# Optimization experiments

Measured on AMD Instinct MI355X. Metric: run time of the kernel, lower is better.

## Reference

```python
"""Hybrid decoder trunk (Hymba-style parallel head groups) with two causal token mixers.

Each layer is a single mixer sub-layer with DeepNorm post-normalisation and adaLN conditioning:
    shift, scale, gate = split(SiLU(c) @ W_ada + b_ada)
    h   = x * (1 + scale) + shift                           # modulated (already normalised) stream
    P   = h @ W_in  -> [uA | vA | zA | q | k | vB | zB]     # single combined input projection
    yA  = chunked gMLP spatial gating unit (8 groups, 128-position causal chunks)
    yB  = stick-breaking attention (8 heads, strictly causal, 128-query blocks)
    y   = concat(SiLU(zA) * yA, SiLU(zB) * yB) @ W_out       # single output projection
    x   = LayerNorm(alpha * x + gate * y),  alpha = (2*DEPTH)^(1/4)
Inputs: x (BATCH, SEQ, D_MODEL) f32, c (BATCH, D_MODEL) f32, per-layer weights stacked on a DEPTH axis.
Output: (BATCH, SEQ, D_MODEL).
"""
import math
import jax, jax.numpy as jnp
from jax import lax
import numpy as np

D_MODEL = 1024
BATCH = 8
SEQ = 2048
DEPTH = 1

D_MIX = D_MODEL
D_A = D_MIX // 2
D_B = D_MIX - D_A
N_GROUPS_A = 8
GROUP_DIM_A = D_A // N_GROUPS_A
HEAD_DIM = 64
N_HEADS_B = D_B // HEAD_DIM
CHUNK = 128
Q_BLOCK = 128
D_IN_PROJ = 3 * D_A + 4 * D_B
LN_EPS = 1e-5
DEEPNORM_ALPHA = (2.0 * DEPTH) ** 0.25
DEEPNORM_BETA = (8.0 * DEPTH) ** -0.25


def layer_norm(x, g, b):
    xf = x.astype(jnp.float32)
    mu = jnp.mean(xf, axis=-1, keepdims=True)
    var = jnp.mean(jnp.square(xf - mu), axis=-1, keepdims=True)
    y = (xf - mu) * lax.rsqrt(var + LN_EPS) * g.astype(jnp.float32) + b.astype(jnp.float32)
    return y.astype(x.dtype)


def chunked_sgu(u, v, ln_g, ln_b, w_s, b_s):
    """gMLP spatial gating within causal chunks of CHUNK positions.
    u, v: (B, S, D_A) after GELU; w_s: (G, CHUNK, CHUNK); b_s: (G, CHUNK)."""
    bsz, seq, _ = u.shape
    n_chunks = seq // CHUNK
    v = layer_norm(v, ln_g, ln_b)
    v = v.reshape(bsz, n_chunks, CHUNK, N_GROUPS_A, GROUP_DIM_A)
    causal = jnp.tril(jnp.ones((CHUNK, CHUNK), dtype=bool))
    w = jnp.where(causal[None], w_s, 0.0).astype(v.dtype)
    mixed = jnp.einsum('gts,bnsgc->bntgc', w, v) + b_s.T[None, None, :, :, None]
    return u * mixed.reshape(bsz, seq, D_A)


def stick_breaking_attention(q, k, v):
    """Strictly causal stick-breaking attention.
    q, k, v: (B, H, S, Dh). A[t,s] = sigmoid(z_ts) * prod_{s<j<t} (1 - sigmoid(z_tj))."""
    bsz, n_heads, seq, dh = q.shape
    n_blocks = seq // Q_BLOCK
    scale = 1.0 / math.sqrt(dh)
    q_blocks = q.reshape(bsz, n_heads, n_blocks, Q_BLOCK, dh).transpose(2, 0, 1, 3, 4)
    s_pos = jnp.arange(seq)

    def one_block(args):
        qb, blk = args
        z = jnp.einsum('bhtd,bhsd->bhts', qb, k).astype(jnp.float32) * scale
        t_pos = blk * Q_BLOCK + jnp.arange(Q_BLOCK)
        causal = s_pos[None, :] < t_pos[:, None]
        log_beta = jax.nn.log_sigmoid(z)
        log_1m_beta = jnp.where(causal, -jax.nn.softplus(z), 0.0)
        log_stick = lax.cumsum(log_1m_beta, axis=3, reverse=True) - log_1m_beta
        a = jnp.where(causal, jnp.exp(log_beta + log_stick), 0.0).astype(v.dtype)
        return jnp.einsum('bhts,bhsd->bhtd', a, v)

    out = lax.map(one_block, (q_blocks, jnp.arange(n_blocks)))
    return out.transpose(1, 0, 3, 2, 4).reshape(bsz, seq, n_heads * dh)


def setup_inputs(seed: int = 0) -> dict:
    key = jax.random.key(seed)
    ks = jax.random.split(key, 12)
    f32 = jnp.float32
    x = jax.random.normal(ks[0], (BATCH, SEQ, D_MODEL), f32)
    c = jax.random.normal(ks[1], (BATCH, D_MODEL), f32)
    w_ada = jax.random.normal(ks[2], (DEPTH, D_MODEL, 3 * D_MODEL), f32) * (0.5 * D_MODEL ** -0.5)
    b_ada = jax.random.normal(ks[3], (DEPTH, 3 * D_MODEL), f32) * 0.02
    w_in = jax.random.normal(ks[4], (DEPTH, D_MODEL, D_IN_PROJ), f32) * D_MODEL ** -0.5
    sgu_ln_g = 1.0 + 0.05 * jax.random.normal(ks[5], (DEPTH, D_A), f32)
    sgu_ln_b = 0.02 * jax.random.normal(ks[6], (DEPTH, D_A), f32)
    w_spatial = jax.random.normal(ks[7], (DEPTH, N_GROUPS_A, CHUNK, CHUNK), f32) * CHUNK ** -0.5
    b_spatial = 1.0 + 0.1 * jax.random.normal(ks[8], (DEPTH, N_GROUPS_A, CHUNK), f32)
    w_out = jax.random.normal(ks[9], (DEPTH, D_MIX, D_MODEL), f32) * (DEEPNORM_BETA * D_MIX ** -0.5)
    ln_g = 1.0 + 0.05 * jax.random.normal(ks[10], (DEPTH, D_MODEL), f32)
    ln_b = 0.02 * jax.random.normal(ks[11], (DEPTH, D_MODEL), f32)
    return {"x": x, "c": c, "w_ada": w_ada, "b_ada": b_ada, "w_in": w_in,
            "sgu_ln_g": sgu_ln_g, "sgu_ln_b": sgu_ln_b, "w_spatial": w_spatial,
            "b_spatial": b_spatial, "w_out": w_out, "ln_g": ln_g, "ln_b": ln_b}


def reference(x, c, w_ada, b_ada, w_in, sgu_ln_g, sgu_ln_b, w_spatial, b_spatial, w_out, ln_g, ln_b):
    bsz, seq, _ = x.shape
    split_points = np.cumsum([D_A, D_A, D_A, D_B, D_B, D_B])
    silu_c = jax.nn.silu(c)
    for layer in range(DEPTH):
        mod = silu_c @ w_ada[layer] + b_ada[layer]
        shift, scale, gate = jnp.split(mod, 3, axis=-1)
        h = x * (1.0 + scale[:, None, :]) + shift[:, None, :]

        proj = h @ w_in[layer]
        u_a, v_a, z_a, q, k, v_b, z_b = jnp.split(proj, split_points, axis=-1)

        y_a = chunked_sgu(jax.nn.gelu(u_a), jax.nn.gelu(v_a), sgu_ln_g[layer], sgu_ln_b[layer],
                          w_spatial[layer], b_spatial[layer])

        def heads(t):
            return t.reshape(bsz, seq, N_HEADS_B, HEAD_DIM).transpose(0, 2, 1, 3)
        y_b = stick_breaking_attention(heads(q), heads(k), heads(v_b))

        y = jnp.concatenate([jax.nn.silu(z_a) * y_a, jax.nn.silu(z_b) * y_b], axis=-1)
        y = y @ w_out[layer]

        x = layer_norm(DEEPNORM_ALPHA * x + gate[:, None, :] * y, ln_g[layer], ln_b[layer])
    return x
```

## Files before the change

kernel.hip:

```cpp
#include <hip/hip_runtime.h>
#include <hip/hip_cooperative_groups.h>
#include <cstdint>
#include <cstdio>
namespace cg = cooperative_groups;

#ifndef MODE
#define MODE 0
#endif

typedef unsigned short bf16_t;
typedef short bf16x8 __attribute__((ext_vector_type(8)));
typedef _Float16 f16x8 __attribute__((ext_vector_type(8)));
typedef float f32x4 __attribute__((ext_vector_type(4)));
typedef float f32x16 __attribute__((ext_vector_type(16)));
typedef unsigned u32x2 __attribute__((ext_vector_type(2)));
typedef unsigned u32x4 __attribute__((ext_vector_type(4)));

constexpr int D_MODEL = 1024, BATCH = 8, SEQ = 2048, NTOK = BATCH * SEQ;
constexpr int NPROJ = 3584, CHUNK = 128, NGRP = 8, NHEAD = 8;
constexpr int C_U = 0, C_V = 512, C_ZA = 1024, C_Q = 1536, C_K = 2048, C_VB = 2560, C_ZB = 3072;
constexpr float LN_EPS = 1e-5f;
constexpr float ALPHA = 1.189207115002721f;
constexpr float LOG2E = 1.4426950408889634f;
constexpr float QSCALE = 0.125f * LOG2E;
constexpr int NT = 512;
constexpr int LDS_BYTES = 131072 + 16;

__device__ __forceinline__ bf16_t f2bf(float f) { unsigned u = __float_as_uint(f); u += 0x7fffu + ((u >> 16) & 1u); return (bf16_t)(u >> 16); }
__device__ __forceinline__ float bf2f(bf16_t b) { return __uint_as_float(((unsigned)b) << 16); }
__device__ __forceinline__ float bflo(unsigned w) { return __uint_as_float(w << 16); }
__device__ __forceinline__ float bfhi(unsigned w) { return __uint_as_float(w & 0xffff0000u); }
typedef float f32x2_ __attribute__((ext_vector_type(2)));
typedef __bf16 bf16x2_ __attribute__((ext_vector_type(2)));
typedef _Float16 f16x2_ __attribute__((ext_vector_type(2)));
__device__ __forceinline__ unsigned cvt_pk_bf16(float lo, float hi) { f32x2_ v = {lo, hi}; return __builtin_bit_cast(unsigned, __builtin_convertvector(v, bf16x2_)); }
__device__ __forceinline__ unsigned cvt_pk_f16(float lo, float hi) { f32x2_ v = {lo, hi}; return __builtin_bit_cast(unsigned, __builtin_convertvector(v, f16x2_)); }
__device__ __forceinline__ float sigmoidf_(float v) { return __builtin_amdgcn_rcpf(1.0f + __builtin_amdgcn_exp2f(-v * LOG2E)); }
__device__ __forceinline__ float siluf_(float v) { return v * sigmoidf_(v); }
__device__ __forceinline__ float geluf_(float v) { return v * sigmoidf_(1.5957691216057308f * (v + 0.044715f * v * v * v)); }

constexpr size_t OFF_MOD = 0;
constexpr size_t OFF_HB = 1 << 20;
constexpr size_t OFF_WIN = OFF_HB + (size_t)NTOK * D_MODEL * 2;
constexpr size_t OFF_WOUT = OFF_WIN + (size_t)NPROJ * D_MODEL * 2;
constexpr size_t OFF_WSP = OFF_WOUT + (size_t)D_MODEL * D_MODEL * 2;
constexpr size_t OFF_PROJ = OFF_WSP + (size_t)NGRP * CHUNK * CHUNK * 2;
constexpr size_t OFF_Y = OFF_PROJ + (size_t)NTOK * NPROJ * 2;

struct Params {
    const float* x; const float* c; const float* w_ada; const float* b_ada; const float* w_in; const float* sgu_g; const float* sgu_b;
    const float* w_sp; const float* b_sp; const float* w_out; const float* ln_g; const float* ln_b;
    float* out; unsigned char* ws; int phase; int pad;
};


#define XB_TMO      128
#define XB_XCNT(j)  (256  + 64 * (j))
#define XB_XSUB(j)  (1280 + 64 * (j))
#define XB_XGEN(j)  (2304 + 64 * (j))
#define XB_TOP      3328
#define XB_TOPGEN   3392
#define XCD_BAR_WORDS 3456
#define XB_SPIN_CAP (1u << 18)
#define LAS __attribute__((address_space(3)))
__device__ __forceinline__ unsigned xb_ld(unsigned* p)              { return __hip_atomic_load(p, __ATOMIC_RELAXED, __HIP_MEMORY_SCOPE_AGENT); }
__device__ __forceinline__ unsigned xb_add(unsigned* p, unsigned v) { return __hip_atomic_fetch_add(p, v, __ATOMIC_RELAXED, __HIP_MEMORY_SCOPE_AGENT); }
__device__ __forceinline__ unsigned xb_xcc_id() { return (unsigned)__builtin_amdgcn_s_getreg((3 << 11) | 20) & 0xFu; }
#define XB_SPIN(cond, bar) do { unsigned _sp = 0; while (cond) { __builtin_amdgcn_s_sleep(1); \
    if ((++_sp & 255u) == 0u) { if (xb_ld(&(bar)[XB_TMO])) break; if (_sp > XB_SPIN_CAP) { atomicAdd(&(bar)[XB_TMO], 1u); break; } } } } while (0)
struct XcdBarrier { unsigned* bar; unsigned x; volatile LAS unsigned* st; };
__device__ __forceinline__ XcdBarrier xcd_barrier_post(unsigned* bar, volatile LAS unsigned* st) {
    XcdBarrier b; b.bar = bar; b.x = xb_xcc_id(); b.st = st;
    if (threadIdx.x == 0) (void)xb_add(&bar[XB_XCNT(b.x)], 1u);
    return b;
}
__device__ __forceinline__ void xcd_barrier_complete(unsigned* bar, unsigned x, unsigned& nloc, unsigned& nx) {
    const unsigned G = gridDim.x * gridDim.y * gridDim.z;
    unsigned sum, cnt, mine, sp = 0u;
    for (;;) {
        sum = 0u; cnt = 0u; mine = 0u;
#pragma unroll
        for (unsigned j = 0; j < 16; ++j) { const unsigned c = xb_ld(&bar[XB_XCNT(j)]); sum += c; cnt += (c > 0u) ? 1u : 0u; mine = (j == x) ? c : mine; }
        if (sum == G) break;
        __builtin_amdgcn_s_sleep(1);
        if ((++sp & 255u) == 0u) { if (xb_ld(&bar[XB_TMO])) break; if (sp > XB_SPIN_CAP) { atomicAdd(&bar[XB_TMO], 1u); break; } }
    }
    nloc = mine > 0u ? mine : 1u; nx = cnt > 0u ? cnt : 1u;
}
__device__ __forceinline__ void xcd_barrier(const XcdBarrier& b) {
    asm volatile("s_waitcnt vmcnt(0)" ::: "memory");
    __syncthreads();
    if (threadIdx.x == 0) {
        unsigned* bar = b.bar;
        __builtin_amdgcn_s_waitcnt(0);
        unsigned nloc = b.st[0], nx = b.st[1];
        if (nloc == 0u) { xcd_barrier_complete(bar, b.x, nloc, nx); b.st[0] = nloc; b.st[1] = nx; }
        const unsigned old = xb_add(&bar[XB_XSUB(b.x)], 1u);
        const unsigned gen = old / nloc;
        if (old + 1u == (gen + 1u) * nloc) {
            __builtin_amdgcn_fence(__ATOMIC_RELEASE, "agent");
            asm volatile("s_waitcnt vmcnt(0)" ::: "memory");
            const unsigned og = xb_add(&bar[XB_TOP], 1u);
            const unsigned tg = og / nx;
            if (og + 1u == (tg + 1u) * nx) xb_add(&bar[XB_TOPGEN], 1u);
            else XB_SPIN(xb_ld(&bar[XB_TOPGEN]) == tg, bar);
            __builtin_amdgcn_fence(__ATOMIC_ACQUIRE, "agent");
            xb_add(&bar[XB_XGEN(b.x)], 1u);
            asm volatile("s_waitcnt vmcnt(0)" ::: "memory");
        } else {
            XB_SPIN(xb_ld(&bar[XB_XGEN(b.x)]) == gen, bar);
            __builtin_amdgcn_fence(__ATOMIC_ACQUIRE, "agent");
            asm volatile("s_waitcnt vmcnt(0)" ::: "memory");
        }
    }
    __syncthreads();
}
constexpr size_t OFF_BAR = 128 * 1024;

__device__ void p0_prologue(const Params& p, unsigned char* lds) {
    int tid = threadIdx.x; asm volatile("" : "+v"(tid)); const int lane = tid & 63, wave = tid >> 6;
    float* mod = (float*)(p.ws + OFF_MOD);
    float* sc = (float*)lds;
    float* red = (float*)(lds + 32768);
    for (int it = blockIdx.x; it < 96; it += gridDim.x) {
        for (int i = tid; i < 8 * 1024; i += NT) sc[i] = siluf_(p.c[i]);
        __syncthreads();
        const int q = tid & 7, r = tid >> 3; const int c0 = it * 32 + q * 4;
        float acc[8][4];
#pragma unroll
        for (int b = 0; b < 8; ++b) { acc[b][0] = 0.f; acc[b][1] = 0.f; acc[b][2] = 0.f; acc[b][3] = 0.f; }
#pragma unroll 4
        for (int i = 0; i < 16; ++i) { const int k = r + 64 * i; const f32x4 w = *(const f32x4*)(p.w_ada + (size_t)k * 3072 + c0);
#pragma unroll
            for (int b = 0; b < 8; ++b) { const float s = sc[b * 1024 + k]; acc[b][0] += s * w[0]; acc[b][1] += s * w[1]; acc[b][2] += s * w[2]; acc[b][3] += s * w[3]; } }
#pragma unroll
        for (int b = 0; b < 8; ++b)
#pragma unroll
            for (int j = 0; j < 4; ++j) { float v = acc[b][j]; v += __shfl_xor(v, 8); v += __shfl_xor(v, 16); v += __shfl_xor(v, 32); acc[b][j] = v; }
        if (lane < 8) {
#pragma unroll
            for (int b = 0; b < 8; ++b)
#pragma unroll
                for (int j = 0; j < 4; ++j) red[(wave * 8 + q) * 32 + b * 4 + j] = acc[b][j];
        }
        __syncthreads();
        if (tid < 256) { const int b = tid >> 5, col = tid & 31, qq = col >> 2, j = col & 3; float s = 0.f;
#pragma unroll
            for (int w = 0; w < 8; ++w) s += red[(w * 8 + qq) * 32 + b * 4 + j];
            mod[b * 3072 + it * 32 + col] = s + p.b_ada[it * 32 + col]; }
        __syncthreads();
    }
    float* tb = (float*)(lds + 49152);
    for (int tile = blockIdx.x; tile < 896 + 256; tile += gridDim.x) {
        const float* W; bf16_t* Wt; int N, tk, tn;
        if (tile < 896) { W = p.w_in; Wt = (bf16_t*)(p.ws + OFF_WIN); N = NPROJ; tk = tile / 56; tn = tile % 56; }
        else { const int t2 = tile - 896; W = p.w_out; Wt = (bf16_t*)(p.ws + OFF_WOUT); N = D_MODEL; tk = t2 / 16; tn = t2 % 16; }
        const int k0 = tk * 64, n0 = tn * 64;
        { const int n4 = tid & 15, kk = tid >> 4;
#pragma unroll
          for (int i = 0; i < 2; ++i) { const int k = kk + 32 * i; const f32x4 v = *(const f32x4*)(W + (size_t)(k0 + k) * N + n0 + n4 * 4);
              tb[k * 65 + n4 * 4 + 0] = v[0]; tb[k * 65 + n4 * 4 + 1] = v[1]; tb[k * 65 + n4 * 4 + 2] = v[2]; tb[k * 65 + n4 * 4 + 3] = v[3]; } }
        __syncthreads();
        { const int n = tid >> 3, ks = tid & 7; u32x4 o;
          o[0] = cvt_pk_bf16(tb[(ks * 8 + 0) * 65 + n], tb[(ks * 8 + 1) * 65 + n]); o[1] = cvt_pk_bf16(tb[(ks * 8 + 2) * 65 + n], tb[(ks * 8 + 3) * 65 + n]);
          o[2] = cvt_pk_bf16(tb[(ks * 8 + 4) * 65 + n], tb[(ks * 8 + 5) * 65 + n]); o[3] = cvt_pk_bf16(tb[(ks * 8 + 6) * 65 + n], tb[(ks * 8 + 7) * 65 + n]);
          *(u32x4*)(Wt + (size_t)(n0 + n) * D_MODEL + k0 + ks * 8) = o; }
        __syncthreads();
    }
    bf16_t* wsp = (bf16_t*)(p.ws + OFF_WSP);
    for (int i = blockIdx.x * NT + tid; i < NGRP * CHUNK * CHUNK / 8; i += gridDim.x * NT) {
        const int e = i * 8, t = (e >> 7) & 127, s0 = e & 127;
        const f32x4 a = *(const f32x4*)(p.w_sp + e), b = *(const f32x4*)(p.w_sp + e + 4);
        float v[8] = {a[0], a[1], a[2], a[3], b[0], b[1], b[2], b[3]};
#pragma unroll
        for (int j = 0; j < 8; ++j) v[j] = (s0 + j <= t) ? v[j] : 0.f;
        u32x4 o; o[0] = cvt_pk_bf16(v[0], v[1]); o[1] = cvt_pk_bf16(v[2], v[3]); o[2] = cvt_pk_bf16(v[4], v[5]); o[3] = cvt_pk_bf16(v[6], v[7]);
        *(u32x4*)(wsp + e) = o;
    }
}

__device__ void p_hconv(const Params& p) {
    const float* mod = (const float*)(p.ws + OFF_MOD); bf16_t* hb = (bf16_t*)(p.ws + OFF_HB);
    int tid = threadIdx.x; asm volatile("" : "+v"(tid));
    const size_t stride = (size_t)gridDim.x * NT, total = (size_t)NTOK * D_MODEL / 8;
    for (size_t i0 = (size_t)blockIdx.x * NT + tid; i0 < total; i0 += 4 * stride) {
        f32x4 x0[4], x1[4];
#pragma unroll
        for (int u = 0; u < 4; ++u) { const size_t i = i0 + u * stride; if (i < total) { x0[u] = __builtin_nontemporal_load((const f32x4*)(p.x + i * 8)); x1[u] = __builtin_nontemporal_load((const f32x4*)(p.x + i * 8 + 4)); } }
#pragma unroll
        for (int u = 0; u < 4; ++u) { const size_t i = i0 + u * stride; if (i < total) {
            const size_t e = i * 8; const int col = (int)(e & 1023); const int b = (int)(e >> 21);
            const f32x4 sh0 = *(const f32x4*)(mod + b * 3072 + col), sh1 = *(const f32x4*)(mod + b * 3072 + col + 4);
            const f32x4 sc0 = *(const f32x4*)(mod + b * 3072 + 1024 + col), sc1 = *(const f32x4*)(mod + b * 3072 + 1024 + col + 4);
            const f32x4 h0 = x0[u] * (1.0f + sc0) + sh0, h1 = x1[u] * (1.0f + sc1) + sh1;
            u32x4 o; o[0] = cvt_pk_bf16(h0[0], h0[1]); o[1] = cvt_pk_bf16(h0[2], h0[3]); o[2] = cvt_pk_bf16(h1[0], h1[1]); o[3] = cvt_pk_bf16(h1[2], h1[3]);
            *(u32x4*)(hb + e) = o; } }
    }
}

constexpr int BM = 256, BK = 64, HALF = 128, NXCD = 8, WGM = 8, HT = HALF * BK;
__device__ __forceinline__ int lds_byte(int r, int c) { int st = (r >> 4) * 2 + (c >> 5), rr = r & 15, cc = c & 31, ob = rr * 64 + cc * 2; return st * 1024 + (ob ^ (((ob >> 9) & 1) << 5)); }
__device__ __forceinline__ void stage_rc(int b, int& R, int& C) { int st = b / 1024, sb = b % 1024, swz = sb ^ (((sb >> 9) & 1) << 5); R = (st >> 1) * 16 + swz / 64; C = (st & 1) * 32 + (swz % 64) / 2; }

struct TileOrder {
    int nM, nN, nwg, G, c;
    __device__ void init(int M, int N, int G_, int c_) { nM = M / BM; nN = N / BM; nwg = nM * nN; G = G_; c = c_; }
    __device__ bool next(int i, int& pm, int& pn) const {
        const long L = (long)i * G + c; if (L >= nwg) return false;
        int wgid = (int)L; { const int q = nwg / NXCD, r = nwg % NXCD, xcd = wgid % NXCD, off = wgid / NXCD; wgid = (xcd < r ? xcd * (q + 1) : r * (q + 1) + (xcd - r) * q) + off; }
        const int nig = WGM * nN, gid = wgid / nig, fm = gid * WGM, gsz = (nM - fm) < WGM ? (nM - fm) : WGM;
        pm = fm + ((wgid % nig) % gsz); pn = (wgid % nig) / gsz; return true;
    }
};

__device__ __forceinline__ void gemm_tile(const bf16_t* __restrict__ A, const bf16_t* __restrict__ Bt, const int K, const int brow, const int bcol, bf16_t* shm, f32x4 (&acc)[2][2][4][2]) {
#define SA(b, h) (shm + ((b) * 2 + (h)) * HT)
#define SB(b, h) (shm + (4 + (b) * 2 + (h)) * HT)
#define STAGE(P, BASE, br, kt) do { const char* _gb = (const char*)(BASE) + ((size_t)(br) * K + (size_t)(kt) * BK) * 2; \
    for (int _i = 0; _i < 2; ++_i) { int _b = gtx * 16 + _i * 8192; \
      __builtin_amdgcn_global_load_lds((const unsigned*)(_gb + soff[_i]), (__attribute__((address_space(3))) unsigned*)((char*)(P) + _b), 16, 0, 0); } } while (0)
#define LDA(dst, b, h) for (int m = 0; m < 4; ++m) for (int k = 0; k < 2; ++k) \
    dst[m][k] = *reinterpret_cast<const bf16x8*>((char*)SA(b, h) + lds_byte(wr * 64 + m * 16 + fr, k * 32 + fq * 8))
#define LDB(dst, b, h) for (int n = 0; n < 2; ++n) for (int k = 0; k < 2; ++k) \
    dst[n][k] = *reinterpret_cast<const bf16x8*>((char*)SB(b, h) + lds_byte(wc * 32 + n * 16 + fr, k * 32 + fq * 8))
#define MMA(ai, bj, At_, Bt_) do { __builtin_amdgcn_s_setprio(1); \
    for (int m = 0; m < 4; ++m) for (int n = 0; n < 2; ++n) for (int k = 0; k < 2; ++k) \
      acc[ai][bj][m][n] = __builtin_amdgcn_mfma_f32_16x16x32_bf16(Bt_[n][k], At_[m][k], acc[ai][bj][m][n], 0, 0, 0); \
    __builtin_amdgcn_s_setprio(0); } while (0)
#define WAIT_V(n) asm volatile("s_waitcnt vmcnt(" #n ")" ::: "memory")
#define WAIT_L(n) asm volatile("s_waitcnt lgkmcnt(" #n ")" ::: "memory")
#define BAR __builtin_amdgcn_s_barrier()
#define SCHED __builtin_amdgcn_sched_barrier(0)
    int gtx = threadIdx.x; asm volatile("" : "+v"(gtx));
    const int wid = gtx >> 6, lane = gtx & 63, wr = __builtin_amdgcn_readfirstlane(wid >> 2), wc = wid & 3, fr = lane & 15, fq = lane >> 4;
#pragma unroll
    for (int a = 0; a < 2; ++a)
#pragma unroll
        for (int b = 0; b < 2; ++b)
#pragma unroll
            for (int m = 0; m < 4; ++m)
#pragma unroll
                for (int n = 0; n < 2; ++n) acc[a][b][m][n] = (f32x4){0.f, 0.f, 0.f, 0.f};
    bf16x8 At[4][2], B0[2][2], B1[2][2];
    unsigned soff[2];
    for (int _i = 0; _i < 2; ++_i) { int _r, _c; stage_rc(gtx * 16 + _i * 8192, _r, _c); soff[_i] = (unsigned)(_r * K + _c) * 2u; }
    const int nt = K / BK;
    STAGE(SB(0, 0), Bt, bcol, 0); STAGE(SA(0, 0), A, brow, 0);
    STAGE(SB(0, 1), Bt, bcol + HALF, 0); STAGE(SA(0, 1), A, brow + HALF, 0);
    if (wr == 1) BAR;
    WAIT_V(4); BAR;
    STAGE(SB(1, 0), Bt, bcol, 1); STAGE(SA(1, 0), A, brow, 1); STAGE(SB(1, 1), Bt, bcol + HALF, 1);
    WAIT_V(6); BAR;
    for (int t = 0; t < nt - 2; t += 2) {
        LDB(B0, 0, 0); SCHED; LDA(At, 0, 0); STAGE(SA(1, 1), A, brow + HALF, t + 1);
        WAIT_L(8); BAR; WAIT_L(0); MMA(0, 0, At, B0); BAR; SCHED;
        LDB(B1, 0, 1); STAGE(SB(0, 0), Bt, bcol, t + 2);
        BAR; WAIT_L(0); MMA(0, 1, At, B1); BAR;
        LDA(At, 0, 1); STAGE(SA(0, 0), A, brow, t + 2);
        BAR; WAIT_L(0); MMA(1, 0, At, B0); BAR; SCHED;
        STAGE(SB(0, 1), Bt, bcol + HALF, t + 2);
        WAIT_V(6); BAR; MMA(1, 1, At, B1); BAR;
        LDB(B0, 1, 0); SCHED; LDA(At, 1, 0); STAGE(SA(0, 1), A, brow + HALF, t + 2);
        WAIT_L(8); BAR; WAIT_L(0); MMA(0, 0, At, B0); BAR; SCHED;
        LDB(B1, 1, 1); STAGE(SB(1, 0), Bt, bcol, t + 3);
        BAR; WAIT_L(0); MMA(0, 1, At, B1); BAR;
        LDA(At, 1, 1); STAGE(SA(1, 0), A, brow, t + 3);
        BAR; WAIT_L(0); MMA(1, 0, At, B0); BAR; SCHED;
        STAGE(SB(1, 1), Bt, bcol + HALF, t + 3);
        WAIT_V(6); BAR; MMA(1, 1, At, B1); BAR;
    }
    { LDB(B0, 0, 0); LDA(At, 0, 0); STAGE(SA(1, 1), A, brow + HALF, nt - 1);
      BAR; WAIT_L(0); MMA(0, 0, At, B0); BAR;
      LDB(B1, 0, 1); BAR; WAIT_L(0); MMA(0, 1, At, B1); BAR;
      LDA(At, 0, 1); WAIT_V(4); BAR; WAIT_L(0); MMA(1, 0, At, B0); MMA(1, 1, At, B1); BAR; }
    { LDB(B0, 1, 0); LDA(At, 1, 0); WAIT_V(2); BAR; WAIT_L(0); MMA(0, 0, At, B0); BAR;
      LDB(B1, 1, 1); WAIT_V(0); BAR; WAIT_L(0); MMA(0, 1, At, B1); BAR;
      LDA(At, 1, 1); BAR; WAIT_L(0); MMA(1, 0, At, B0); MMA(1, 1, At, B1); BAR; }
    if (wr == 0) BAR;
#undef SA
#undef SB
#undef STAGE
#undef LDA
#undef LDB
#undef MMA
}

__device__ void p_inproj(const Params& p, unsigned char* lds) {
    const bf16_t* hb = (const bf16_t*)(p.ws + OFF_HB); const bf16_t* winT = (const bf16_t*)(p.ws + OFF_WIN); bf16_t* proj = (bf16_t*)(p.ws + OFF_PROJ);
    TileOrder ord; ord.init(NTOK, NPROJ, gridDim.x, blockIdx.x);
    for (int i = 0;; ++i) {
        int pm, pn; if (!ord.next(i, pm, pn)) break;
        f32x4 acc[2][2][4][2];
        gemm_tile(hb, winT, D_MODEL, pm * BM, pn * BM, (bf16_t*)lds, acc);
        int tx = threadIdx.x; asm volatile("" : "+v"(tx));
        const int wid = tx >> 6, lane = tx & 63, wr = wid >> 2, wc = wid & 3, fr = lane & 15, fq = lane >> 4;
        const int seg = pn >> 1;
#pragma unroll
        for (int ai = 0; ai < 2; ++ai)
#pragma unroll
            for (int m = 0; m < 4; ++m) {
                const int row = pm * BM + ai * HALF + wr * 64 + m * 16 + fr;
                bf16_t* rowp = proj + (size_t)row * NPROJ + pn * BM + wc * 32 + fq * 4;
#pragma unroll
                for (int bj = 0; bj < 2; ++bj)
#pragma unroll
                    for (int n = 0; n < 2; ++n) {
                        f32x4 v = acc[ai][bj][m][n];
                        if (seg <= 1) { v[0] = geluf_(v[0]); v[1] = geluf_(v[1]); v[2] = geluf_(v[2]); v[3] = geluf_(v[3]); }
                        else if (seg == 2 || seg == 6) { v[0] = siluf_(v[0]); v[1] = siluf_(v[1]); v[2] = siluf_(v[2]); v[3] = siluf_(v[3]); }
                        else if (seg == 3) { v = v * QSCALE; }
                        u32x2 o; o[0] = cvt_pk_bf16(v[0], v[1]); o[1] = cvt_pk_bf16(v[2], v[3]);
                        *(u32x2*)(rowp + bj * HALF + n * 16) = o;
                    }
            }
        asm volatile("s_waitcnt vmcnt(0)" ::: "memory");
    }
}

constexpr size_t OFF_STATS = 256 * 1024;
__device__ void p_outproj(const Params& p, unsigned char* lds, const XcdBarrier& bar, const bool fused) {
    const bf16_t* yb = (const bf16_t*)(p.ws + OFF_Y); const bf16_t* woutT = (const bf16_t*)(p.ws + OFF_WOUT); const float* mod = (const float*)(p.ws + OFF_MOD);
    TileOrder ord; ord.init(NTOK, D_MODEL, gridDim.x, blockIdx.x);
    for (int i = 0;; ++i) {
        int pm, pn; if (!ord.next(i, pm, pn)) break;
        f32x4 acc[2][2][4][2];
        gemm_tile(yb, woutT, D_MODEL, pm * BM, pn * BM, (bf16_t*)lds, acc);
        int tx = threadIdx.x; asm volatile("" : "+v"(tx));
        const int wid = tx >> 6, lane = tx & 63, wr = wid >> 2, wc = wid & 3, fr = lane & 15, fq = lane >> 4;
        const int b = (pm * BM) / SEQ; const int col0 = pn * BM + wc * 32 + fq * 4;
        {   f32x4 gate[2][2];
#pragma unroll
            for (int bj = 0; bj < 2; ++bj)
#pragma unroll
                for (int n = 0; n < 2; ++n) gate[bj][n] = *(const f32x4*)(mod + b * 3072 + 2048 + col0 + bj * HALF + n * 16);
#pragma unroll
            for (int ai = 0; ai < 2; ++ai) {
                f32x4 xv[4][2][2];
#pragma unroll
                for (int m = 0; m < 4; ++m) { const size_t off = (size_t)(pm * BM + ai * HALF + wr * 64 + m * 16 + fr) * D_MODEL + col0;
#pragma unroll
                    for (int bj = 0; bj < 2; ++bj)
#pragma unroll
                        for (int n = 0; n < 2; ++n) xv[m][bj][n] = __builtin_nontemporal_load((const f32x4*)(p.x + off + bj * HALF + n * 16)); }
#pragma unroll
                for (int m = 0; m < 4; ++m)
#pragma unroll
                    for (int bj = 0; bj < 2; ++bj)
#pragma unroll
                        for (int n = 0; n < 2; ++n) acc[ai][bj][m][n] = xv[m][bj][n] * ALPHA + gate[bj][n] * acc[ai][bj][m][n];
            } }
        if (!fused) {
#pragma unroll
            for (int ai = 0; ai < 2; ++ai)
#pragma unroll
                for (int m = 0; m < 4; ++m) { const size_t off = (size_t)(pm * BM + ai * HALF + wr * 64 + m * 16 + fr) * D_MODEL + col0;
#pragma unroll
                    for (int bj = 0; bj < 2; ++bj)
#pragma unroll
                        for (int n = 0; n < 2; ++n) *(f32x4*)(p.out + off + bj * HALF + n * 16) = acc[ai][bj][m][n]; }
            asm volatile("s_waitcnt vmcnt(0)" ::: "memory");
            continue;
        }
        float* P = (float*)lds;
        float* S = (float*)(lds + 8192);
        float* gstats = (float*)(p.ws + OFF_STATS);
#pragma unroll
        for (int ai = 0; ai < 2; ++ai)
#pragma unroll
            for (int m = 0; m < 4; ++m) { float s1 = 0.f, s2 = 0.f;
#pragma unroll
                for (int bj = 0; bj < 2; ++bj)
#pragma unroll
                    for (int n = 0; n < 2; ++n) { const f32x4 v = acc[ai][bj][m][n]; s1 += (v[0] + v[1]) + (v[2] + v[3]); s2 += (v[0] * v[0] + v[1] * v[1]) + (v[2] * v[2] + v[3] * v[3]); }
                s1 += __shfl_xor(s1, 16); s2 += __shfl_xor(s2, 16); s1 += __shfl_xor(s1, 32); s2 += __shfl_xor(s2, 32);
                if (fq == 0) { const int rl = ai * HALF + wr * 64 + m * 16 + fr; P[(rl * 4 + wc) * 2] = s1; P[(rl * 4 + wc) * 2 + 1] = s2; } }
        __syncthreads();
        if (tx < 256) { const f32x4 a = *(const f32x4*)(P + tx * 8), c2 = *(const f32x4*)(P + tx * 8 + 4);
            float* gp = gstats + ((size_t)(pm * BM + tx) * 4 + pn) * 2; gp[0] = (a[0] + a[2]) + (c2[0] + c2[2]); gp[1] = (a[1] + a[3]) + (c2[1] + c2[3]); }
        xcd_barrier(bar);
        if (tx < 256) { const float* gp = gstats + (size_t)(pm * BM + tx) * 8; const f32x4 a = *(const f32x4*)gp, c2 = *(const f32x4*)(gp + 4);
            const float mean = ((a[0] + a[2]) + (c2[0] + c2[2])) * (1.0f / 1024.f); const float ex2 = ((a[1] + a[3]) + (c2[1] + c2[3])) * (1.0f / 1024.f);
            const float var = fmaxf(ex2 - mean * mean, 0.f); S[tx * 2] = mean; S[tx * 2 + 1] = 1.0f / sqrtf(var + LN_EPS); }
        __syncthreads();
        {   f32x4 gg[2][2], bb[2][2];
#pragma unroll
            for (int bj = 0; bj < 2; ++bj)
#pragma unroll
                for (int n = 0; n < 2; ++n) { gg[bj][n] = *(const f32x4*)(p.ln_g + col0 + bj * HALF + n * 16); bb[bj][n] = *(const f32x4*)(p.ln_b + col0 + bj * HALF + n * 16); }
#pragma unroll
            for (int ai = 0; ai < 2; ++ai)
#pragma unroll
                for (int m = 0; m < 4; ++m) { const int rl = ai * HALF + wr * 64 + m * 16 + fr; const float mean = S[rl * 2], rstd = S[rl * 2 + 1];
                    const size_t off = (size_t)(pm * BM + rl) * D_MODEL + col0;
#pragma unroll
                    for (int bj = 0; bj < 2; ++bj)
#pragma unroll
                        for (int n = 0; n < 2; ++n) __builtin_nontemporal_store((acc[ai][bj][m][n] - mean) * rstd * gg[bj][n] + bb[bj][n], (f32x4*)(p.out + off + bj * HALF + n * 16)); } }
    }
}

constexpr int KROW = 72;
__device__ __forceinline__ float relu_(float x) { int i = __builtin_bit_cast(int, x); i = i > 0 ? i : 0; return __builtin_bit_cast(float, i); }
__device__ __forceinline__ void softplus_pack(const f32x16& z, f16x8 (&lf)[2]) {
    unsigned w[8];
#pragma unroll
    for (int i = 0; i < 8; ++i) {
        const float z0 = z[2 * i], z1 = z[2 * i + 1];
        const float l0 = __builtin_amdgcn_logf(1.0f + __builtin_amdgcn_exp2f(-__builtin_fabsf(z0))), l1 = __builtin_amdgcn_logf(1.0f + __builtin_amdgcn_exp2f(-__builtin_fabsf(z1)));
        w[i] = cvt_pk_f16(relu_(z0) + l0, relu_(z1) + l1);
    }
    u32x4 t0 = {w[0], w[1], w[2], w[3]}, t1 = {w[4], w[5], w[6], w[7]};
    lf[0] = __builtin_bit_cast(f16x8, t0); lf[1] = __builtin_bit_cast(f16x8, t1);
}
__device__ __forceinline__ void expo_pack(const f32x16& z, const f32x16& cum, bf16x8 (&pf)[2]) {
    unsigned w[8];
#pragma unroll
    for (int i = 0; i < 8; ++i) w[i] = cvt_pk_bf16(__builtin_amdgcn_exp2f(z[2 * i] + cum[2 * i]), __builtin_amdgcn_exp2f(z[2 * i + 1] + cum[2 * i + 1]));
    u32x4 t0 = {w[0], w[1], w[2], w[3]}, t1 = {w[4], w[5], w[6], w[7]};
    pf[0] = __builtin_bit_cast(bf16x8, t0); pf[1] = __builtin_bit_cast(bf16x8, t1);
}
__device__ __forceinline__ void exp_pack(const f32x16& e, bf16x8 (&pf)[2]) {
    unsigned w[8];
#pragma unroll
    for (int i = 0; i < 8; ++i) w[i] = cvt_pk_bf16(__builtin_amdgcn_exp2f(e[2 * i]), __builtin_amdgcn_exp2f(e[2 * i + 1]));
    u32x4 t0 = {w[0], w[1], w[2], w[3]}, t1 = {w[4], w[5], w[6], w[7]};
    pf[0] = __builtin_bit_cast(bf16x8, t0); pf[1] = __builtin_bit_cast(bf16x8, t1);
}
__device__ __forceinline__ f32x16 bcast16(float v) { f32x16 r;
#pragma unroll
    for (int i = 0; i < 16; ++i) r[i] = v;
    return r; }

__device__ __forceinline__ void tile_transpose(float* reg, const f32x16& acc, const float add, const int c, const int hh, const int lane, f32x4 (&out)[4]) {
    asm volatile("" ::: "memory");
#pragma unroll
    for (int g4 = 0; g4 < 4; ++g4) { f32x4 v = {acc[4 * g4 + 0] + add, acc[4 * g4 + 1] + add, acc[4 * g4 + 2] + add, acc[4 * g4 + 3] + add}; *(f32x4*)(reg + c * 36 + 8 * g4 + 4 * hh) = v; }
    asm volatile("" ::: "memory");
    const int t = lane >> 1, half = lane & 1;
#pragma unroll
    for (int j = 0; j < 4; ++j) out[j] = *(const f32x4*)(reg + t * 36 + half * 16 + 4 * j);
    asm volatile("" ::: "memory");
}

__device__ __forceinline__ void attn_unit(const Params& p, unsigned char* lds, const int b, const int h, const int qb) {
    const bf16_t* proj = (const bf16_t*)(p.ws + OFF_PROJ); bf16_t* yb = (bf16_t*)(p.ws + OFF_Y);
    int tid = threadIdx.x; asm volatile("" : "+v"(tid)); const int lane = tid & 63, wave = __builtin_amdgcn_readfirstlane(tid >> 6), c = lane & 31, hh = lane >> 5;
    bf16_t* Ks = (bf16_t*)lds;
    bf16_t* Vt = (bf16_t*)(lds + 2 * 64 * KROW * 2);
    const size_t tokbase = (size_t)b * SEQ; const int q0 = qb * 256, tq0 = q0 + wave * 32;
    bf16x8 qf[4];
    { const bf16_t* qp = proj + (tokbase + tq0 + c) * NPROJ + C_Q + h * 64 + hh * 8;
#pragma unroll
      for (int ks = 0; ks < 4; ++ks) qf[ks] = *(const bf16x8*)(qp + ks * 16);
#pragma unroll
      for (int ks = 0; ks < 4; ++ks) asm volatile("" : "+v"(qf[ks])); }
    f16x8 uf[2], nones;
#pragma unroll
    for (int ks2 = 0; ks2 < 2; ++ks2)
#pragma unroll
        for (int jj = 0; jj < 8; ++jj) { const int key = 16 * ks2 + 8 * (jj >> 2) + 4 * hh + (jj & 3); uf[ks2][jj] = (key >= c) ? (_Float16)-1.0f : (_Float16)0.0f; }
#pragma unroll
    for (int jj = 0; jj < 8; ++jj) nones[jj] = (_Float16)-1.0f;
    f32x16 o0 = bcast16(0.f), o1 = bcast16(0.f);
    float R = 0.f;
    const int ntile = (q0 + 256) / 64;
    const int skey = tid >> 3, sch = tid & 7; const int spk = (skey & ~12) | ((skey & 4) << 1) | ((skey & 8) >> 1);
    u32x4 kreg, vreg;
    { const bf16_t* kp = proj + (tokbase + (ntile - 1) * 64 + skey) * NPROJ + h * 64 + sch * 8; kreg = *(const u32x4*)(kp + C_K); vreg = *(const u32x4*)(kp + C_VB); }
    volatile int* flags = (volatile int*)(lds + 73728);
    bool wdone = false;
    int buf = 0;
    { *(u32x4*)(Ks + (buf * 64 + skey) * KROW + sch * 8) = kreg;
      bf16_t* vp = Vt + (buf * 64 + sch * 8) * KROW + spk;
#pragma unroll
      for (int e = 0; e < 4; ++e) { vp[(2 * e) * KROW] = (bf16_t)(vreg[e] & 0xffffu); vp[(2 * e + 1) * KROW] = (bf16_t)(vreg[e] >> 16); } }
    __syncthreads();
    for (int kt = ntile - 1; kt >= 0; --kt) {
        if (kt > 0) { const bf16_t* kp = proj + (tokbase + (kt - 1) * 64 + skey) * NPROJ + h * 64 + sch * 8; kreg = *(const u32x4*)(kp + C_K); vreg = *(const u32x4*)(kp + C_VB); }
        const bf16_t* Kb = Ks + buf * 64 * KROW; const bf16_t* Vb = Vt + buf * 64 * KROW;
        if (wdone) {
        } else if (kt * 64 + 64 <= tq0) {
            f32x16 z1 = bcast16(0.f), z0 = bcast16(0.f);
#pragma unroll
            for (int ks = 0; ks < 4; ++ks) { const bf16x8 kf = *(const bf16x8*)(Kb + (32 + c) * KROW + ks * 16 + hh * 8); z1 = __builtin_amdgcn_mfma_f32_32x32x16_bf16(kf, qf[ks], z1, 0, 0, 0); }
#pragma unroll
            for (int ks = 0; ks < 4; ++ks) { const bf16x8 kf = *(const bf16x8*)(Kb + (c) * KROW + ks * 16 + hh * 8); z0 = __builtin_amdgcn_mfma_f32_32x32x16_bf16(kf, qf[ks], z0, 0, 0, 0); }
            f16x8 lf1[2], lf0[2];
            softplus_pack(z1, lf1);
            f32x16 e1 = z1 + R, e0 = z0 + R;
            e1 = __builtin_amdgcn_mfma_f32_32x32x16_f16(uf[0], lf1[0], e1, 0, 0, 0);
            e1 = __builtin_amdgcn_mfma_f32_32x32x16_f16(uf[1], lf1[1], e1, 0, 0, 0);
            e0 = __builtin_amdgcn_mfma_f32_32x32x16_f16(nones, lf1[0], e0, 0, 0, 0);
            e0 = __builtin_amdgcn_mfma_f32_32x32x16_f16(nones, lf1[1], e0, 0, 0, 0);
            softplus_pack(z0, lf0);
            e0 = __builtin_amdgcn_mfma_f32_32x32x16_f16(uf[0], lf0[0], e0, 0, 0, 0);
            e0 = __builtin_amdgcn_mfma_f32_32x32x16_f16(uf[1], lf0[1], e0, 0, 0, 0);
            bf16x8 pf1[2], pf0[2];
            exp_pack(e1, pf1);
#pragma unroll
            for (int ks2 = 0; ks2 < 2; ++ks2) {
                const bf16x8 v0 = *(const bf16x8*)(Vb + (c) * KROW + 32 + ks2 * 16 + hh * 8), v1 = *(const bf16x8*)(Vb + (32 + c) * KROW + 32 + ks2 * 16 + hh * 8);
                o0 = __builtin_amdgcn_mfma_f32_32x32x16_bf16(v0, pf1[ks2], o0, 0, 0, 0); o1 = __builtin_amdgcn_mfma_f32_32x32x16_bf16(v1, pf1[ks2], o1, 0, 0, 0);
            }
            exp_pack(e0, pf0);
            R = __shfl(e0[0] - z0[0], c);
#pragma unroll
            for (int ks2 = 0; ks2 < 2; ++ks2) {
                const bf16x8 v0 = *(const bf16x8*)(Vb + (c) * KROW + ks2 * 16 + hh * 8), v1 = *(const bf16x8*)(Vb + (32 + c) * KROW + ks2 * 16 + hh * 8);
                o0 = __builtin_amdgcn_mfma_f32_32x32x16_bf16(v0, pf0[ks2], o0, 0, 0, 0); o1 = __builtin_amdgcn_mfma_f32_32x32x16_bf16(v1, pf0[ks2], o1, 0, 0, 0);
            }
        } else {
#pragma unroll 1
            for (int sub = 1; sub >= 0; --sub) {
                const int ks0 = kt * 64 + sub * 32;
                if (ks0 <= tq0) {
                    f32x16 z = bcast16(0.f);
#pragma unroll
                    for (int ks = 0; ks < 4; ++ks) { const bf16x8 kf = *(const bf16x8*)(Kb + (sub * 32 + c) * KROW + ks * 16 + hh * 8); z = __builtin_amdgcn_mfma_f32_32x32x16_bf16(kf, qf[ks], z, 0, 0, 0); }
                    if (ks0 == tq0) {
#pragma unroll
                        for (int r = 0; r < 16; ++r) { const int s = (r & 3) + 8 * (r >> 2) + 4 * hh; z[r] = (s >= c) ? -__builtin_inff() : z[r]; }
                    }
                    f16x8 lf[2]; softplus_pack(z, lf);
                    f32x16 cum = bcast16(R);
                    cum = __builtin_amdgcn_mfma_f32_32x32x16_f16(uf[0], lf[0], cum, 0, 0, 0);
                    cum = __builtin_amdgcn_mfma_f32_32x32x16_f16(uf[1], lf[1], cum, 0, 0, 0);
                    bf16x8 pf[2]; expo_pack(z, cum, pf);
                    R = __shfl(cum[0], c);
#pragma unroll
                    for (int ks2 = 0; ks2 < 2; ++ks2) {
                        const bf16x8 v0 = *(const bf16x8*)(Vb + (c) * KROW + sub * 32 + ks2 * 16 + hh * 8), v1 = *(const bf16x8*)(Vb + (32 + c) * KROW + sub * 32 + ks2 * 16 + hh * 8);
                        o0 = __builtin_amdgcn_mfma_f32_32x32x16_bf16(v0, pf[ks2], o0, 0, 0, 0); o1 = __builtin_amdgcn_mfma_f32_32x32x16_bf16(v1, pf[ks2], o1, 0, 0, 0);
                    }
                }
            }
        }
        wdone = (__builtin_amdgcn_ballot_w64(R > -160.0f) == 0ull);
        if (lane == 0) flags[(kt & 1) * 8 + wave] = wdone ? 1 : 0;
        if (kt > 0) {
            const int nb = buf ^ 1;
            *(u32x4*)(Ks + (nb * 64 + skey) * KROW + sch * 8) = kreg;
            bf16_t* vp = Vt + (nb * 64 + sch * 8) * KROW + spk;
#pragma unroll
            for (int e = 0; e < 4; ++e) { vp[(2 * e) * KROW] = (bf16_t)(vreg[e] & 0xffffu); vp[(2 * e + 1) * KROW] = (bf16_t)(vreg[e] >> 16); }
        }
        __syncthreads();
        buf ^= 1;
        { int alld = 1;
#pragma unroll
          for (int w = 0; w < 8; ++w) alld &= flags[(kt & 1) * 8 + w];
          if (__builtin_amdgcn_readfirstlane(alld)) break; }
    }
    { float* reg = (float*)(lds + 36864 + wave * 4608);
      const int t = lane >> 1, half = lane & 1; const size_t tok = tokbase + tq0 + t;
      const bf16_t* zp = proj + tok * NPROJ + C_ZB + h * 64 + half * 16; bf16_t* yp = yb + tok * D_MODEL + 512 + h * 64 + half * 16;
      u32x4 zz[2][2];
#pragma unroll
      for (int dt = 0; dt < 2; ++dt) { zz[dt][0] = *(const u32x4*)(zp + dt * 32); zz[dt][1] = *(const u32x4*)(zp + dt * 32 + 8); }
#pragma unroll
      for (int dt = 0; dt < 2; ++dt) { f32x4 ov[4]; tile_transpose(reg, dt ? o1 : o0, 0.f, c, hh, lane, ov);
#pragma unroll
          for (int q = 0; q < 2; ++q) { const u32x4 z4 = zz[dt][q]; const f32x4 a = ov[2 * q], b2 = ov[2 * q + 1]; u32x4 o;
              o[0] = cvt_pk_bf16(bflo(z4[0]) * a[0], bfhi(z4[0]) * a[1]); o[1] = cvt_pk_bf16(bflo(z4[1]) * a[2], bfhi(z4[1]) * a[3]);
              o[2] = cvt_pk_bf16(bflo(z4[2]) * b2[0], bfhi(z4[2]) * b2[1]); o[3] = cvt_pk_bf16(bflo(z4[3]) * b2[2], bfhi(z4[3]) * b2[3]);
              *(u32x4*)(yp + dt * 32 + 8 * q) = o; } } }
}

constexpr int VROW = 136;
__device__ __forceinline__ void sgu_item(const Params& p, unsigned char* lds, const int ch, const int hf) {
    const bf16_t* proj = (const bf16_t*)(p.ws + OFF_PROJ); bf16_t* yb = (bf16_t*)(p.ws + OFF_Y); const bf16_t* wsp = (const bf16_t*)(p.ws + OFF_WSP);
    int tid = threadIdx.x; asm volatile("" : "+v"(tid)); const int lane = tid & 63, wave = __builtin_amdgcn_readfirstlane(tid >> 6), c = lane & 31, hh = lane >> 5;
    float* stats = (float*)(lds + 73728);
    bf16_t* vw = (bf16_t*)(lds + wave * 8704);
    const size_t tok0 = (size_t)ch * CHUNK;
    const int g = hf * 4 + (wave >> 1), ct = wave & 1, ch0 = g * 64 + ct * 32;
    u32x4 vv[2][4];
#pragma unroll
    for (int i = 0; i < 2; ++i) { const bf16_t* vp = proj + (tok0 + lane + 64 * i) * NPROJ + C_V + ch0;
#pragma unroll
        for (int j = 0; j < 4; ++j) vv[i][j] = *(const u32x4*)(vp + 8 * j); }
    bf16x8 wf[20];
#pragma unroll
    for (int tt = 0; tt < 4; ++tt) { const bf16_t* wrow = wsp + ((size_t)g * CHUNK + tt * 32 + c) * CHUNK + hh * 8;
#pragma unroll
        for (int ks = 0; ks < 2 * (tt + 1); ++ks) wf[tt * (tt + 1) + ks] = *(const bf16x8*)(wrow + ks * 16); }
    { const int l16 = lane & 15, tq = lane >> 4;
#pragma unroll
      for (int it4 = 0; it4 < 4; ++it4) { const int token = wave * 16 + it4 * 4 + tq; const bf16_t* vp = proj + (tok0 + token) * NPROJ + C_V + l16 * 8; float s1 = 0.f, s2 = 0.f;
          u32x4 w[4];
#pragma unroll
          for (int i = 0; i < 4; ++i) w[i] = *(const u32x4*)(vp + i * 128);
#pragma unroll
          for (int i = 0; i < 4; ++i)
#pragma unroll
              for (int e = 0; e < 4; ++e) { const float a = bflo(w[i][e]), bb = bfhi(w[i][e]); s1 += a + bb; s2 += a * a + bb * bb; }
#pragma unroll
          for (int o = 1; o < 16; o <<= 1) { s1 += __shfl_xor(s1, o); s2 += __shfl_xor(s2, o); }
          const float mean = s1 * (1.0f / 512.f); const float var = fmaxf(s2 * (1.0f / 512.f) - mean * mean, 0.f);
          if (l16 == 0) { stats[token * 2] = mean; stats[token * 2 + 1] = 1.0f / sqrtf(var + LN_EPS); } } }
    __syncthreads();
#pragma unroll
    for (int i = 0; i < 2; ++i) { const int sidx = lane + 64 * i; const float mean = stats[sidx * 2], rstd = stats[sidx * 2 + 1];
#pragma unroll
        for (int j = 0; j < 4; ++j)
#pragma unroll
            for (int e = 0; e < 4; ++e) { const int cl = 8 * j + 2 * e; const unsigned w = vv[i][j][e];
                const float a = (bflo(w) - mean) * rstd * p.sgu_g[ch0 + cl] + p.sgu_b[ch0 + cl], bb = (bfhi(w) - mean) * rstd * p.sgu_g[ch0 + cl + 1] + p.sgu_b[ch0 + cl + 1];
                vw[cl * VROW + sidx] = f2bf(a); vw[(cl + 1) * VROW + sidx] = f2bf(bb); } }
    asm volatile("" ::: "memory");
    const bf16_t* vrow = vw + c * VROW + hh * 8;
    float* reg = (float*)(lds + 74752 + wave * 4608);
#pragma unroll
    for (int tt = 0; tt < 4; ++tt) {
        const float bs = p.b_sp[g * CHUNK + tt * 32 + c];
        const int t2 = lane >> 1, half = lane & 1; const size_t tok = tok0 + tt * 32 + t2;
        const bf16_t* up = proj + tok * NPROJ + C_U + ch0 + half * 16; const bf16_t* zp = proj + tok * NPROJ + C_ZA + ch0 + half * 16; bf16_t* yp = yb + tok * D_MODEL + ch0 + half * 16;
        const u32x4 u0 = *(const u32x4*)(up), u1 = *(const u32x4*)(up + 8), z0 = *(const u32x4*)(zp), z1 = *(const u32x4*)(zp + 8);
// ... 99 lines not shown
```

Baseline: 353.5 us.

## Split tail in-proj GEMM tiles into half-M units and prefetch weight-transpose loads

The input-projection GEMM now splits the leftover tiles of the last wave into two half-height (128-row) units, so more workgroups share the tail instead of a few running full tiles. gemm_tile gains a `half` flag that skips the second A half's LDS reads and MMAs. The prologue's weight-transpose loop now software-prefetches the next tile's global loads during the LDS transpose. The adaLN matvec loads all 16 weight vectors up front with nontemporal hints. Half units still stage the unused A half into LDS, so those loads are wasted bandwidth.

```diff
diff --git a/kernel.hip b/kernel.hip
--- a/kernel.hip
+++ b/kernel.hip
@@ -129,8 +129,11 @@
         float acc[8][4];
 #pragma unroll
         for (int b = 0; b < 8; ++b) { acc[b][0] = 0.f; acc[b][1] = 0.f; acc[b][2] = 0.f; acc[b][3] = 0.f; }
-#pragma unroll 4
-        for (int i = 0; i < 16; ++i) { const int k = r + 64 * i; const f32x4 w = *(const f32x4*)(p.w_ada + (size_t)k * 3072 + c0);
+        f32x4 wv[16];
+#pragma unroll
+        for (int i = 0; i < 16; ++i) wv[i] = __builtin_nontemporal_load((const f32x4*)(p.w_ada + (size_t)(r + 64 * i) * 3072 + c0));
+#pragma unroll
+        for (int i = 0; i < 16; ++i) { const int k = r + 64 * i; const f32x4 w = wv[i];
 #pragma unroll
             for (int b = 0; b < 8; ++b) { const float s = sc[b * 1024 + k]; acc[b][0] += s * w[0]; acc[b][1] += s * w[1]; acc[b][2] += s * w[2]; acc[b][3] += s * w[3]; } }
 #pragma unroll
@@ -151,21 +154,27 @@
         __syncthreads();
     }
     float* tb = (float*)(lds + 49152);
-    for (int tile = blockIdx.x; tile < 896 + 256; tile += gridDim.x) {
-        const float* W; bf16_t* Wt; int N, tk, tn;
-        if (tile < 896) { W = p.w_in; Wt = (bf16_t*)(p.ws + OFF_WIN); N = NPROJ; tk = tile / 56; tn = tile % 56; }
-        else { const int t2 = tile - 896; W = p.w_out; Wt = (bf16_t*)(p.ws + OFF_WOUT); N = D_MODEL; tk = t2 / 16; tn = t2 % 16; }
-        const int k0 = tk * 64, n0 = tn * 64;
-        { const int n4 = tid & 15, kk = tid >> 4;
-#pragma unroll
-          for (int i = 0; i < 2; ++i) { const int k = kk + 32 * i; const f32x4 v = *(const f32x4*)(W + (size_t)(k0 + k) * N + n0 + n4 * 4);
-              tb[k * 65 + n4 * 4 + 0] = v[0]; tb[k * 65 + n4 * 4 + 1] = v[1]; tb[k * 65 + n4 * 4 + 2] = v[2]; tb[k * 65 + n4 * 4 + 3] = v[3]; } }
-        __syncthreads();
-        { const int n = tid >> 3, ks = tid & 7; u32x4 o;
-          o[0] = cvt_pk_bf16(tb[(ks * 8 + 0) * 65 + n], tb[(ks * 8 + 1) * 65 + n]); o[1] = cvt_pk_bf16(tb[(ks * 8 + 2) * 65 + n], tb[(ks * 8 + 3) * 65 + n]);
-          o[2] = cvt_pk_bf16(tb[(ks * 8 + 4) * 65 + n], tb[(ks * 8 + 5) * 65 + n]); o[3] = cvt_pk_bf16(tb[(ks * 8 + 6) * 65 + n], tb[(ks * 8 + 7) * 65 + n]);
-          *(u32x4*)(Wt + (size_t)(n0 + n) * D_MODEL + k0 + ks * 8) = o; }
-        __syncthreads();
+    {   const int n4 = tid & 15, kk = tid >> 4;
+        f32x4 v0, v1; int tile = blockIdx.x;
+        auto tile_src = [&](int tl, const float*& W, bf16_t*& Wt, int& N, int& k0, int& n0) {
+            if (tl < 896) { W = p.w_in; Wt = (bf16_t*)(p.ws + OFF_WIN); N = NPROJ; k0 = (tl / 56) * 64; n0 = (tl % 56) * 64; }
+            else { const int t2 = tl - 896; W = p.w_out; Wt = (bf16_t*)(p.ws + OFF_WOUT); N = D_MODEL; k0 = (t2 / 16) * 64; n0 = (t2 % 16) * 64; } };
+        if (tile < 896 + 256) { const float* W; bf16_t* Wt; int N, k0, n0; tile_src(tile, W, Wt, N, k0, n0);
+            v0 = __builtin_nontemporal_load((const f32x4*)(W + (size_t)(k0 + kk) * N + n0 + n4 * 4)); v1 = __builtin_nontemporal_load((const f32x4*)(W + (size_t)(k0 + kk + 32) * N + n0 + n4 * 4)); }
+        for (; tile < 896 + 256; tile += gridDim.x) {
+            const float* W; bf16_t* Wt; int N, k0, n0; tile_src(tile, W, Wt, N, k0, n0);
+            tb[kk * 65 + n4 * 4 + 0] = v0[0]; tb[kk * 65 + n4 * 4 + 1] = v0[1]; tb[kk * 65 + n4 * 4 + 2] = v0[2]; tb[kk * 65 + n4 * 4 + 3] = v0[3];
+            tb[(kk + 32) * 65 + n4 * 4 + 0] = v1[0]; tb[(kk + 32) * 65 + n4 * 4 + 1] = v1[1]; tb[(kk + 32) * 65 + n4 * 4 + 2] = v1[2]; tb[(kk + 32) * 65 + n4 * 4 + 3] = v1[3];
+            __syncthreads();
+            const int nt2 = tile + gridDim.x;
+            if (nt2 < 896 + 256) { const float* W2; bf16_t* Wt2; int N2, k02, n02; tile_src(nt2, W2, Wt2, N2, k02, n02);
+                v0 = __builtin_nontemporal_load((const f32x4*)(W2 + (size_t)(k02 + kk) * N2 + n02 + n4 * 4)); v1 = __builtin_nontemporal_load((const f32x4*)(W2 + (size_t)(k02 + kk + 32) * N2 + n02 + n4 * 4)); }
+            { const int n = tid >> 3, ks = tid & 7; u32x4 o;
+              o[0] = cvt_pk_bf16(tb[(ks * 8 + 0) * 65 + n], tb[(ks * 8 + 1) * 65 + n]); o[1] = cvt_pk_bf16(tb[(ks * 8 + 2) * 65 + n], tb[(ks * 8 + 3) * 65 + n]);
+              o[2] = cvt_pk_bf16(tb[(ks * 8 + 4) * 65 + n], tb[(ks * 8 + 5) * 65 + n]); o[3] = cvt_pk_bf16(tb[(ks * 8 + 6) * 65 + n], tb[(ks * 8 + 7) * 65 + n]);
+              *(u32x4*)(Wt + (size_t)(n0 + n) * D_MODEL + k0 + ks * 8) = o; }
+            __syncthreads();
+        }
     }
     bf16_t* wsp = (bf16_t*)(p.ws + OFF_WSP);
     for (int i = blockIdx.x * NT + tid; i < NGRP * CHUNK * CHUNK / 8; i += gridDim.x * NT) {
@@ -205,15 +214,15 @@
 struct TileOrder {
     int nM, nN, nwg, G, c;
     __device__ void init(int M, int N, int G_, int c_) { nM = M / BM; nN = N / BM; nwg = nM * nN; G = G_; c = c_; }
-    __device__ bool next(int i, int& pm, int& pn) const {
-        const long L = (long)i * G + c; if (L >= nwg) return false;
-        int wgid = (int)L; { const int q = nwg / NXCD, r = nwg % NXCD, xcd = wgid % NXCD, off = wgid / NXCD; wgid = (xcd < r ? xcd * (q + 1) : r * (q + 1) + (xcd - r) * q) + off; }
+    __device__ bool next(int i, int& pm, int& pn) const { const long L = (long)i * G + c; if (L >= nwg) return false; map((int)L, pm, pn); return true; }
+    __device__ void map(int L, int& pm, int& pn) const {
+        int wgid = L; { const int q = nwg / NXCD, r = nwg % NXCD, xcd = wgid % NXCD, off = wgid / NXCD; wgid = (xcd < r ? xcd * (q + 1) : r * (q + 1) + (xcd - r) * q) + off; }
         const int nig = WGM * nN, gid = wgid / nig, fm = gid * WGM, gsz = (nM - fm) < WGM ? (nM - fm) : WGM;
-        pm = fm + ((wgid % nig) % gsz); pn = (wgid % nig) / gsz; return true;
+        pm = fm + ((wgid % nig) % gsz); pn = (wgid % nig) / gsz;
     }
 };
 
-__device__ __forceinline__ void gemm_tile(const bf16_t* __restrict__ A, const bf16_t* __restrict__ Bt, const int K, const int brow, const int bcol, bf16_t* shm, f32x4 (&acc)[2][2][4][2]) {
+__device__ __forceinline__ void gemm_tile(const bf16_t* __restrict__ A, const bf16_t* __restrict__ Bt, const int K, const int brow, const int bcol, bf16_t* shm, f32x4 (&acc)[2][2][4][2], const bool half = false) {
 #define SA(b, h) (shm + ((b) * 2 + (h)) * HT)
 #define SB(b, h) (shm + (4 + (b) * 2 + (h)) * HT)
 #define STAGE(P, BASE, br, kt) do { const char* _gb = (const char*)(BASE) + ((size_t)(br) * K + (size_t)(kt) * BK) * 2; \
@@ -256,26 +265,26 @@
         WAIT_L(8); BAR; WAIT_L(0); MMA(0, 0, At, B0); BAR; SCHED;
         LDB(B1, 0, 1); STAGE(SB(0, 0), Bt, bcol, t + 2);
         BAR; WAIT_L(0); MMA(0, 1, At, B1); BAR;
-        LDA(At, 0, 1); STAGE(SA(0, 0), A, brow, t + 2);
-        BAR; WAIT_L(0); MMA(1, 0, At, B0); BAR; SCHED;
+        if (!half) { LDA(At, 0, 1); } STAGE(SA(0, 0), A, brow, t + 2);
+        BAR; WAIT_L(0); if (!half) { MMA(1, 0, At, B0); } BAR; SCHED;
         STAGE(SB(0, 1), Bt, bcol + HALF, t + 2);
-        WAIT_V(6); BAR; MMA(1, 1, At, B1); BAR;
+        WAIT_V(6); BAR; if (!half) { MMA(1, 1, At, B1); } BAR;
         LDB(B0, 1, 0); SCHED; LDA(At, 1, 0); STAGE(SA(0, 1), A, brow + HALF, t + 2);
         WAIT_L(8); BAR; WAIT_L(0); MMA(0, 0, At, B0); BAR; SCHED;
         LDB(B1, 1, 1); STAGE(SB(1, 0), Bt, bcol, t + 3);
         BAR; WAIT_L(0); MMA(0, 1, At, B1); BAR;
-        LDA(At, 1, 1); STAGE(SA(1, 0), A, brow, t + 3);
-        BAR; WAIT_L(0); MMA(1, 0, At, B0); BAR; SCHED;
+        if (!half) { LDA(At, 1, 1); } STAGE(SA(1, 0), A, brow, t + 3);
+        BAR; WAIT_L(0); if (!half) { MMA(1, 0, At, B0); } BAR; SCHED;
         STAGE(SB(1, 1), Bt, bcol + HALF, t + 3);
-        WAIT_V(6); BAR; MMA(1, 1, At, B1); BAR;
+        WAIT_V(6); BAR; if (!half) { MMA(1, 1, At, B1); } BAR;
     }
     { LDB(B0, 0, 0); LDA(At, 0, 0); STAGE(SA(1, 1), A, brow + HALF, nt - 1);
       BAR; WAIT_L(0); MMA(0, 0, At, B0); BAR;
       LDB(B1, 0, 1); BAR; WAIT_L(0); MMA(0, 1, At, B1); BAR;
-      LDA(At, 0, 1); WAIT_V(4); BAR; WAIT_L(0); MMA(1, 0, At, B0); MMA(1, 1, At, B1); BAR; }
+      if (!half) { LDA(At, 0, 1); } WAIT_V(4); BAR; WAIT_L(0); if (!half) { MMA(1, 0, At, B0); MMA(1, 1, At, B1); } BAR; }
     { LDB(B0, 1, 0); LDA(At, 1, 0); WAIT_V(2); BAR; WAIT_L(0); MMA(0, 0, At, B0); BAR;
       LDB(B1, 1, 1); WAIT_V(0); BAR; WAIT_L(0); MMA(0, 1, At, B1); BAR;
-      LDA(At, 1, 1); BAR; WAIT_L(0); MMA(1, 0, At, B0); MMA(1, 1, At, B1); BAR; }
+      if (!half) { LDA(At, 1, 1); } BAR; WAIT_L(0); if (!half) { MMA(1, 0, At, B0); MMA(1, 1, At, B1); } BAR; }
     if (wr == 0) BAR;
 #undef SA
 #undef SB
@@ -288,18 +297,22 @@
 __device__ void p_inproj(const Params& p, unsigned char* lds) {
     const bf16_t* hb = (const bf16_t*)(p.ws + OFF_HB); const bf16_t* winT = (const bf16_t*)(p.ws + OFF_WIN); bf16_t* proj = (bf16_t*)(p.ws + OFF_PROJ);
     TileOrder ord; ord.init(NTOK, NPROJ, gridDim.x, blockIdx.x);
+    const int G = gridDim.x, rem = ord.nwg % G, nsplit = (rem > 0 && 2 * rem <= G) ? rem : 0, nfull = ord.nwg - nsplit, nunits = nfull + 2 * nsplit;
     for (int i = 0;; ++i) {
-        int pm, pn; if (!ord.next(i, pm, pn)) break;
+        const int u = i * G + (int)blockIdx.x; if (u >= nunits) break;
+        int pm, pn; const bool half = (u >= nfull); const int hsel = half ? ((u - nfull) & 1) : 0;
+        ord.map(half ? nfull + ((u - nfull) >> 1) : u, pm, pn);
         f32x4 acc[2][2][4][2];
-        gemm_tile(hb, winT, D_MODEL, pm * BM, pn * BM, (bf16_t*)lds, acc);
+        gemm_tile(hb, winT, D_MODEL, pm * BM + hsel * HALF, pn * BM, (bf16_t*)lds, acc, half);
         int tx = threadIdx.x; asm volatile("" : "+v"(tx));
         const int wid = tx >> 6, lane = tx & 63, wr = wid >> 2, wc = wid & 3, fr = lane & 15, fq = lane >> 4;
         const int seg = pn >> 1;
 #pragma unroll
-        for (int ai = 0; ai < 2; ++ai)
+        for (int ai = 0; ai < 2; ++ai) {
+            if (half && ai == 1) break;
 #pragma unroll
             for (int m = 0; m < 4; ++m) {
-                const int row = pm * BM + ai * HALF + wr * 64 + m * 16 + fr;
+                const int row = pm * BM + hsel * HALF + ai * HALF + wr * 64 + m * 16 + fr;
                 bf16_t* rowp = proj + (size_t)row * NPROJ + pn * BM + wc * 32 + fq * 4;
 #pragma unroll
                 for (int bj = 0; bj < 2; ++bj)
@@ -313,6 +326,7 @@
                         *(u32x2*)(rowp + bj * HALF + n * 16) = o;
                     }
             }
+        }
         asm volatile("s_waitcnt vmcnt(0)" ::: "memory");
     }
 }
```

Measured after the change: 343.3 us. 2.9% less time.
